# Performance work log

Measured on AMD Instinct MI355X. Metric: run time of the kernel, lower is better.

## Reference

```python
"""Hybrid decoder layer: sandwich-normalised parallel token mixers (chunked causal gMLP spatial gating, MoBA block-sparse attention with T5 relative bias, 4-head cross-attention into memory) merged by per-channel sigmoid gates, followed by a sandwich-normalised SwiGLU FFN.

Inputs: x (BATCH, SEQ, D_MODEL), mem (BATCH, MEM_LEN, D_MODEL), per-layer parameters stacked on a leading DEPTH axis, shared T5 bias table rel_bias (REL_BUCKETS, MOBA_HEADS).
Output: (BATCH, SEQ, D_MODEL).
"""
import math
import jax, jax.numpy as jnp
from jax import lax
import numpy as np

D_MODEL = 1024
BATCH = 16
SEQ = 2048
DEPTH = 1

MEM_LEN = 256
EPS = 1e-6
GMLP_GROUPS = 6
GMLP_GROUP_DIM = 128
GMLP_WIDTH = GMLP_GROUPS * GMLP_GROUP_DIM
CHUNK = 128
MOBA_HEADS = 12
HEAD_DIM = 64
MOBA_WIDTH = MOBA_HEADS * HEAD_DIM
MOBA_BLOCK = 256
MOBA_TOPK = 3
Q_CHUNK = 64
REL_BUCKETS = 32
REL_MAX_DIST = 128
MEM_HEADS = 4
MEM_HEAD_DIM = 128
MEM_WIDTH = MEM_HEADS * MEM_HEAD_DIM
N_BRANCHES = 3
D_FF = -(-8 * D_MODEL // (3 * 256)) * 256
IN_WIDTH = 2 * GMLP_WIDTH + 3 * MOBA_WIDTH + MEM_WIDTH + N_BRANCHES * D_MODEL
NEG = -1e30


def rms_norm(x, g):
    xf = x.astype(jnp.float32)
    y = xf * lax.rsqrt(jnp.mean(xf * xf, axis=-1, keepdims=True) + EPS)
    return (y * g.astype(jnp.float32)).astype(x.dtype)


def layer_norm(x, g, b):
    xf = x.astype(jnp.float32)
    mu = jnp.mean(xf, axis=-1, keepdims=True)
    xc = xf - mu
    y = xc * lax.rsqrt(jnp.mean(xc * xc, axis=-1, keepdims=True) + EPS)
    return (y * g.astype(jnp.float32) + b.astype(jnp.float32)).astype(x.dtype)


def t5_bucket(dist):
    max_exact = REL_BUCKETS // 2
    n = jnp.maximum(dist, 0)
    nf = jnp.maximum(n, 1).astype(jnp.float32)
    large = max_exact + (jnp.log(nf / max_exact) / math.log(REL_MAX_DIST / max_exact)
                         * (REL_BUCKETS - max_exact)).astype(jnp.int32)
    large = jnp.minimum(large, REL_BUCKETS - 1)
    return jnp.where(n < max_exact, n, large)


def gmlp_branch(u, v, ln_g, ln_b, w_s, b_s):
    B, S, _ = v.shape
    u = jax.nn.gelu(u)
    v = layer_norm(jax.nn.gelu(v), ln_g, ln_b)
    vc = v.reshape(B, S // CHUNK, CHUNK, GMLP_GROUPS, GMLP_GROUP_DIM)
    causal = jnp.tril(jnp.ones((CHUNK, CHUNK), dtype=bool))
    ws = jnp.where(causal[None], w_s, jnp.zeros_like(w_s))
    mixed = jnp.einsum('gts,bcsgd->bctgd', ws, vc) + b_s.T[None, None, :, :, None]
    return u * mixed.reshape(B, S, GMLP_WIDTH)


def moba_attention(q, k, v, rel_bias):
    B, H, S, d = q.shape
    n_blk = -(-S // MOBA_BLOCK)
    pad = n_blk * MOBA_BLOCK - S
    kp = jnp.pad(k, ((0, 0), (0, 0), (0, pad), (0, 0)))
    vp = jnp.pad(v, ((0, 0), (0, 0), (0, pad), (0, 0)))
    kb = kp.reshape(B, H, n_blk, MOBA_BLOCK, d)
    vb = vp.reshape(B, H, n_blk, MOBA_BLOCK, d)
    kmean = jnp.mean(kb.astype(jnp.float32), axis=3)
    gate = jnp.einsum('bhsd,bhnd->bhsn', q.astype(jnp.float32), kmean)
    cur = jnp.arange(S) // MOBA_BLOCK
    past = jnp.arange(n_blk)[None, :] < cur[:, None]
    gate = jnp.where(past[None, None], gate, NEG)
    k_sel = min(MOBA_TOPK, n_blk)
    _, idx = lax.top_k(gate, k_sel)

    n_qc = S // Q_CHUNK
    qs = q.reshape(B, H, n_qc, Q_CHUNK, d).transpose(0, 2, 1, 3, 4).reshape(B * n_qc, H, Q_CHUNK, d)
    ids = idx.reshape(B, H, n_qc, Q_CHUNK, k_sel).transpose(0, 2, 1, 3, 4).reshape(B * n_qc, H, Q_CHUNK, k_sel)
    bids = jnp.repeat(jnp.arange(B), n_qc)
    cids = jnp.tile(jnp.arange(n_qc), B)
    bias_h = rel_bias.T.astype(jnp.float32)
    h_ix = jnp.arange(H)
    blk_ar = jnp.arange(MOBA_BLOCK)

    def one_chunk(args):
        qc, ic, b, c = args
        kb_b = kb[b]
        vb_b = vb[b]
        t = c * Q_CHUNK + jnp.arange(Q_CHUNK)
        own = (c * Q_CHUNK) // MOBA_BLOCK
        k_g = kb_b[h_ix[:, None, None], ic]
        v_g = vb_b[h_ix[:, None, None], ic]
        key_pos = ic[..., None] * MOBA_BLOCK + blk_ar
        s_sel = jnp.einsum('hqd,hqknd->hqkn', qc, k_g).astype(jnp.float32)
        s_sel = s_sel + bias_h[h_ix[:, None, None, None], t5_bucket(t[None, :, None, None] - key_pos)]
        valid = ic < own
        s_sel = jnp.where(valid[..., None], s_sel, NEG)
        k_o = lax.dynamic_index_in_dim(kb_b, own, axis=1, keepdims=False)
        v_o = lax.dynamic_index_in_dim(vb_b, own, axis=1, keepdims=False)
        dist_o = t[:, None] - (own * MOBA_BLOCK + blk_ar)[None, :]
        s_own = jnp.einsum('hqd,hnd->hqn', qc, k_o).astype(jnp.float32) + bias_h[:, t5_bucket(dist_o)]
        s_own = jnp.where((dist_o >= 0)[None], s_own, NEG)
        logits = jnp.concatenate([s_sel.reshape(H, Q_CHUNK, k_sel * MOBA_BLOCK), s_own], axis=-1)
        p = jax.nn.softmax(logits, axis=-1)
        p_sel = p[..., :k_sel * MOBA_BLOCK].reshape(H, Q_CHUNK, k_sel, MOBA_BLOCK).astype(v.dtype)
        p_own = p[..., k_sel * MOBA_BLOCK:].astype(v.dtype)
        return jnp.einsum('hqkn,hqknd->hqd', p_sel, v_g) + jnp.einsum('hqn,hnd->hqd', p_own, v_o)

    out = lax.map(one_chunk, (qs, ids, bids, cids))
    return out.reshape(B, n_qc, H, Q_CHUNK, d).transpose(0, 2, 1, 3, 4).reshape(B, H, S, d)


def mem_attention(q, mem_n, w_kv):
    B, M, _ = mem_n.shape
    kv = mem_n @ w_kv
    k, v = jnp.split(kv, 2, axis=-1)
    k = k.reshape(B, M, MEM_HEADS, MEM_HEAD_DIM)
    v = v.reshape(B, M, MEM_HEADS, MEM_HEAD_DIM)
    s = jnp.einsum('bshd,bmhd->bhsm', q, k).astype(jnp.float32) * (MEM_HEAD_DIM ** -0.5)
    p = jax.nn.softmax(s, axis=-1).astype(v.dtype)
    return jnp.einsum('bhsm,bmhd->bshd', p, v)


def setup_inputs(seed: int = 0) -> dict:
    key = jax.random.key(seed)
    ks = jax.random.split(key, 24)
    f32 = jnp.float32

    def nrm(k, shape, scale):
        return jax.random.normal(k, shape, f32) * scale

    def gain(k, shape):
        return 1.0 + 0.05 * jax.random.normal(k, shape, f32)

    L, D = DEPTH, D_MODEL
    return {
        "x": nrm(ks[0], (BATCH, SEQ, D), 1.0),
        "mem": nrm(ks[1], (BATCH, MEM_LEN, D), 1.0),
        "ln_mix_pre": gain(ks[2], (L, D)),
        "ln_mix_post": gain(ks[3], (L, D)),
        "ln_ffn_pre": gain(ks[4], (L, D)),
        "ln_ffn_post": gain(ks[5], (L, D)),
        "ln_mem": gain(ks[6], (L, D)),
        "w_in": nrm(ks[7], (L, D, IN_WIDTH), D ** -0.5),
        "ln_v_gain": gain(ks[8], (L, GMLP_WIDTH)),
        "ln_v_bias": nrm(ks[9], (L, GMLP_WIDTH), 0.05),
        "w_spatial": nrm(ks[10], (L, GMLP_GROUPS, CHUNK, CHUNK), CHUNK ** -0.5),
        "b_spatial": 1.0 + nrm(ks[11], (L, GMLP_GROUPS, CHUNK), 0.1),
        "rel_bias": nrm(ks[12], (REL_BUCKETS, MOBA_HEADS), 0.5),
        "w_mem_kv": nrm(ks[13], (L, D, 2 * MEM_WIDTH), D ** -0.5),
        "w_branch_a": nrm(ks[14], (L, GMLP_WIDTH, D), GMLP_WIDTH ** -0.5),
        "w_branch_b": nrm(ks[15], (L, MOBA_WIDTH, D), MOBA_WIDTH ** -0.5),
        "w_branch_c": nrm(ks[16], (L, MEM_WIDTH, D), MEM_WIDTH ** -0.5),
        "w_out": nrm(ks[17], (L, D, D), D ** -0.5),
        "w_ffn_gate": nrm(ks[18], (L, D, D_FF), D ** -0.5),
        "w_ffn_up": nrm(ks[19], (L, D, D_FF), D ** -0.5),
        "w_ffn_down": nrm(ks[20], (L, D_FF, D), D_FF ** -0.5),
    }


def reference(x, mem, ln_mix_pre, ln_mix_post, ln_ffn_pre, ln_ffn_post, ln_mem, w_in,
              ln_v_gain, ln_v_bias, w_spatial, b_spatial, rel_bias, w_mem_kv,
              w_branch_a, w_branch_b, w_branch_c, w_out, w_ffn_gate, w_ffn_up, w_ffn_down):
    B, S, D = x.shape
    split_at = np.cumsum([GMLP_WIDTH, GMLP_WIDTH, MOBA_WIDTH, MOBA_WIDTH, MOBA_WIDTH, MEM_WIDTH]).tolist()
    for l in range(DEPTH):
        h = rms_norm(x, ln_mix_pre[l])
        proj = h @ w_in[l]
        a_u, a_v, b_q, b_k, b_v, c_q, g_logit = jnp.split(proj, split_at, axis=-1)
        a_out = gmlp_branch(a_u, a_v, ln_v_gain[l], ln_v_bias[l], w_spatial[l], b_spatial[l])
        to_heads = lambda t: t.reshape(B, S, MOBA_HEADS, HEAD_DIM).transpose(0, 2, 1, 3)
        b_att = moba_attention(to_heads(b_q) * (HEAD_DIM ** -0.5), to_heads(b_k), to_heads(b_v), rel_bias)
        b_out = b_att.transpose(0, 2, 1, 3).reshape(B, S, MOBA_WIDTH)
        mem_n = rms_norm(mem, ln_mem[l])
        c_out = mem_attention(c_q.reshape(B, S, MEM_HEADS, MEM_HEAD_DIM), mem_n, w_mem_kv[l]).reshape(B, S, MEM_WIDTH)
        gates = jax.nn.sigmoid(g_logit).reshape(B, S, N_BRANCHES, D)
        merged = (gates[:, :, 0] * (a_out @ w_branch_a[l])
                  + gates[:, :, 1] * (b_out @ w_branch_b[l])
                  + gates[:, :, 2] * (c_out @ w_branch_c[l]))
        x = x + rms_norm(merged @ w_out[l], ln_mix_post[l])
        h2 = rms_norm(x, ln_ffn_pre[l])
        f = (jax.nn.silu(h2 @ w_ffn_gate[l]) * (h2 @ w_ffn_up[l])) @ w_ffn_down[l]
        x = x + rms_norm(f, ln_ffn_post[l])
    return x
```

## Files before the change

kernel.hip:

```cpp
#include <hip/hip_runtime.h>
#include <hip/hip_cooperative_groups.h>
#include <cstdio>
#include <cstdint>
namespace cg = cooperative_groups;

typedef unsigned short bf16;
typedef unsigned v4u __attribute__((ext_vector_type(4)));
typedef float f32x4 __attribute__((ext_vector_type(4)));
#define LAS __attribute__((address_space(3)))
#define GAS __attribute__((address_space(1)))

constexpr int BATCH = 16, SEQ = 2048, DM = 1024, T = BATCH * SEQ;
constexpr int MEMLEN = 256, TM = BATCH * MEMLEN;
constexpr int CHUNK = 128;
constexpr int NH = 12, MBLK = 256, NBLK = SEQ / MBLK;
constexpr int MH = 4;
constexpr int DFF = 2816, INW = 7424;
constexpr float EPS = 1e-6f;
constexpr float LOG2E = 1.4426950408889634f;
constexpr float C2Q = 0.125f * LOG2E;
constexpr float C2M = 0.08838834764831845f * LOG2E;

constexpr size_t MiB = 1u << 20;
constexpr size_t DO_H = 0;
// ... 556 lines not shown
struct AttnTensors { const bf16* Q; const bf16* K; const bf16* V; bf16* O; const float* kmean; const float* relb; };
template<int THRL=8> __device__ __forceinline__ void attn_phase(char*lds,const AttnTensors&T,int vcu,int G){
  for(int p=vcu*3;p<768;p+=G*3){
    for(int i=0;i<3&&p+i<768;++i){ const int pr=p+i, bh=pr>>2, s=pr&3, b=bh/NHEADS, h=bh-b*NHEADS; const float*km=T.kmean+(long)b*8*768+h*64;
      attn_unit<THRL>(b,h,s,T.Q,T.K,T.V,T.O,km,T.relb,lds);
      attn_unit<THRL>(b,h,7-s,T.Q,T.K,T.V,T.O,km,T.relb,lds); } }
}
#undef SBAR
#undef WAIT_BAR
}
namespace mix2 {
typedef short bf16x8 __attribute__((ext_vector_type(8)));
typedef short s16x4 __attribute__((ext_vector_type(4)));
typedef float f32x16 __attribute__((ext_vector_type(16)));
typedef float f32x4v __attribute__((ext_vector_type(4)));
typedef unsigned u32x4 __attribute__((ext_vector_type(4)));
typedef unsigned u32x2 __attribute__((ext_vector_type(2)));
typedef __attribute__((address_space(3))) unsigned char* ldsp;
typedef __attribute__((address_space(3))) const unsigned char* ldscp;
__device__ __forceinline__ int crow(int r, int hi) { return (r & 3) + 8 * (r >> 2) + 4 * hi; }
__device__ __forceinline__ s16x4 vtr(ldscp p) { return __builtin_bit_cast(s16x4, __builtin_amdgcn_ds_read_tr16_b64_v4i16((__attribute__((address_space(3))) s16x4*)p)); }
__device__ __forceinline__ unsigned cvt2(float lo, float hi) { typedef float f2 __attribute__((ext_vector_type(2))); typedef __bf16 b2 __attribute__((ext_vector_type(2))); f2 v = {lo, hi}; b2 b = __builtin_convertvector(v, b2); return __builtin_bit_cast(unsigned, b); }
__device__ __forceinline__ float bflo(unsigned w) { return __uint_as_float(w << 16); }
__device__ __forceinline__ float bfhi(unsigned w) { return __uint_as_float(w & 0xffff0000u); }
#define MFMA32(a, b, c) __builtin_amdgcn_mfma_f32_32x32x16_bf16(a, b, c, 0, 0, 0)

constexpr int G_VN = 1024, G_W = 1024 + 32768;
__device__ __forceinline__ void gmlp_phase(ldsp lds, int wave, int vcu, int G, const bf16* gv, const float* gain, const float* bias, const float* wsp, const float* bsp, bf16* mix) {
    const int lane = (int)__builtin_amdgcn_mbcnt_hi(~0u, __builtin_amdgcn_mbcnt_lo(~0u, 0u)), tid = wave * 64 + lane, r32 = lane & 31, hi = lane >> 5;
    __attribute__((address_space(3))) float* stats = (__attribute__((address_space(3))) float*)lds;
    for (int chunk = vcu; chunk < T / CHUNK; chunk += G) {
        const int base = chunk * CHUNK;
        for (int rr = 0; rr < 16; ++rr) { const int row = wave * 16 + rr;
            const unsigned long long* gp = (const unsigned long long*)(gv + (size_t)(base + row) * 768) + lane;
            float v[12]; float s = 0.f;
#pragma unroll
            for (int j = 0; j < 3; ++j) { const unsigned long long w = gp[64 * j]; const unsigned lo = (unsigned)w, hw = (unsigned)(w >> 32);
                v[4 * j] = bflo(lo); v[4 * j + 1] = bfhi(lo); v[4 * j + 2] = bflo(hw); v[4 * j + 3] = bfhi(hw); s += (v[4 * j] + v[4 * j + 1]) + (v[4 * j + 2] + v[4 * j + 3]); }
            const float mu = wave_sum(s) * (1.f / 768.f); float q = 0.f;
#pragma unroll
            for (int j = 0; j < 12; ++j) { const float d = v[j] - mu; q += d * d; }
            const float rstd = rsqrtf(wave_sum(q) * (1.f / 768.f) + EPS);
            if (lane == 0) { stats[2 * row] = mu; stats[2 * row + 1] = rstd; } }
        __syncthreads();
        for (int g = 0; g < 6; ++g) {
#pragma unroll
            for (int k = 0; k < 4; ++k) { const int id = tid + 512 * k, s = id >> 4, c = id & 15, ch = g * 128 + c * 8;
                const u32x4 w = *(const u32x4*)(gv + (size_t)(base + s) * 768 + ch);
                const f32x4v g0 = *(const f32x4v*)(gain + ch), g1 = *(const f32x4v*)(gain + ch + 4), b0 = *(const f32x4v*)(bias + ch), b1 = *(const f32x4v*)(bias + ch + 4);
                const float mu = stats[2 * s], rs = stats[2 * s + 1];
                u32x4 o;
                o.x = cvt2((bflo(w.x) - mu) * rs * g0[0] + b0[0], (bfhi(w.x) - mu) * rs * g0[1] + b0[1]);
                o.y = cvt2((bflo(w.y) - mu) * rs * g0[2] + b0[2], (bfhi(w.y) - mu) * rs * g0[3] + b0[3]);
                o.z = cvt2((bflo(w.z) - mu) * rs * g1[0] + b1[0], (bfhi(w.z) - mu) * rs * g1[1] + b1[1]);
                o.w = cvt2((bflo(w.w) - mu) * rs * g1[2] + b1[2], (bfhi(w.w) - mu) * rs * g1[3] + b1[3]);
                *(__attribute__((address_space(3))) u32x4*)(lds + G_VN + (c >> 2) * 8192 + s * 64 + (c & 3) * 16) = o;
                const int t = s;
                const f32x4v w0 = *(const f32x4v*)(wsp + (size_t)g * 16384 + t * 128 + c * 8), w1 = *(const f32x4v*)(wsp + (size_t)g * 16384 + t * 128 + c * 8 + 4);
                float wv[8] = {w0[0], w0[1], w0[2], w0[3], w1[0], w1[1], w1[2], w1[3]};
#pragma unroll
                for (int j = 0; j < 8; ++j) if (c * 8 + j > t) wv[j] = 0.f;
                u32x4 ow; ow.x = cvt2(wv[0], wv[1]); ow.y = cvt2(wv[2], wv[3]); ow.z = cvt2(wv[4], wv[5]); ow.w = cvt2(wv[6], wv[7]);
                *(__attribute__((address_space(3))) u32x4*)(lds + G_W + t * 256 + ((c ^ (t & 15)) << 4)) = ow; }
            __syncthreads();
            const int tb = wave & 3, dh = wave >> 2;
            f32x16 acc0 = {}, acc1 = {};
            const int trow = 32 * tb + r32;
            ldscp vb = (ldscp)(lds + G_VN + (2 * dh) * 8192 + (8 * hi + ((lane & 15) >> 2)) * 64 + ((lane >> 4) & 1) * 32 + (lane & 3) * 8);
            for (int ks = 0; ks <= 2 * tb + 1; ++ks) {
                const bf16x8 a = *(__attribute__((address_space(3))) const bf16x8*)(lds + G_W + trow * 256 + (((2 * ks + hi) ^ (trow & 15)) << 4));
                const s16x4 l0 = vtr(vb + ks * 1024), h0 = vtr(vb + ks * 1024 + 256), l1 = vtr(vb + 8192 + ks * 1024), h1 = vtr(vb + 8192 + ks * 1024 + 256);
                const bf16x8 v0 = {l0[0], l0[1], l0[2], l0[3], h0[0], h0[1], h0[2], h0[3]}, v1 = {l1[0], l1[1], l1[2], l1[3], h1[0], h1[1], h1[2], h1[3]};
                acc0 = MFMA32(a, v0, acc0); acc1 = MFMA32(a, v1, acc1);
            }
#pragma unroll
            for (int r = 0; r < 16; ++r) { const int tl = 32 * tb + crow(r, hi); const float bs = bsp[g * CHUNK + tl];
                bf16* mp = mix + (size_t)(base + tl) * 2048 + g * 128 + dh * 64 + r32;
                mp[0] = (bf16)f2bf(bf2f(mp[0]) * (acc0[r] + bs)); mp[32] = (bf16)f2bf(bf2f(mp[32]) * (acc1[r] + bs)); }
            __syncthreads();
        }
    }
}

constexpr int M_V = 65536, M_WS = 131072, M_LDS = 131072 + 2048;
__device__ __forceinline__ void memattn_phase(ldsp lds, int wave, int vcu, int G, bf16* mix, const bf16* memkv) {
    const int lane = (int)__builtin_amdgcn_mbcnt_hi(~0u, __builtin_amdgcn_mbcnt_lo(~0u, 0u)), tid = wave * 64 + lane, r32 = lane & 31, hi = lane >> 5;
    __attribute__((address_space(3))) float* wsf = (__attribute__((address_space(3))) float*)(lds + M_WS) + wave * 64;
    for (int task = vcu; task < BATCH * MH * 4; task += G) {
        const int bh = task >> 2, jq = task & 3, b = bh >> 2, h = bh & 3;
#pragma unroll
        for (int k = 0; k < 8; ++k) { const int id = tid + 512 * k, row = id >> 4, c = id & 15;
            const bf16* src = memkv + (size_t)(b * MEMLEN + row) * 1024 + h * 128 + c * 8;
            const u32x4 kk = *(const u32x4*)src, vv = *(const u32x4*)(src + 512);
            *(__attribute__((address_space(3))) u32x4*)(lds + row * 256 + ((c ^ (row & 15)) << 4)) = kk;
            *(__attribute__((address_space(3))) u32x4*)(lds + M_V + (c >> 2) * 16384 + row * 64 + (c & 3) * 16) = vv; }
        __syncthreads();
        for (int qi = 0; qi < 2; ++qi) {
            const int t0 = b * SEQ + (2 * jq + qi) * 256 + wave * 32;
            bf16x8 qr[8];
#pragma unroll
            for (int d0 = 0; d0 < 8; ++d0) qr[d0] = *(const bf16x8*)(mix + (size_t)(t0 + r32) * 2048 + 1536 + h * 128 + d0 * 16 + hi * 8);
            f32x16 o[4]; o[0] = f32x16{}; o[1] = f32x16{}; o[2] = f32x16{}; o[3] = f32x16{};
            float mrow = -INFINITY, lsum = 0.f;
            ldscp vb = (ldscp)(lds + M_V + (4 * hi + ((lane & 15) >> 2)) * 64 + ((lane >> 4) & 1) * 32 + (lane & 3) * 8);
            for (int kc = 0; kc < 4; ++kc) {
                f32x16 p0 = {}, p1 = {};
                const int krow = kc * 64 + r32;
#pragma unroll
                for (int d0 = 0; d0 < 8; ++d0) { const int sw = ((2 * d0 + hi) ^ (r32 & 15)) << 4;
                    const bf16x8 k0 = *(__attribute__((address_space(3))) const bf16x8*)(lds + krow * 256 + sw), k1 = *(__attribute__((address_space(3))) const bf16x8*)(lds + (krow + 32) * 256 + sw);
                    p0 = MFMA32(k0, qr[d0], p0); p1 = MFMA32(k1, qr[d0], p1); }
                float mx = fmaxf(p0[0], p1[0]);
#pragma unroll
                for (int r = 1; r < 16; ++r) mx = fmaxf(mx, fmaxf(p0[r], p1[r]));
                mx = fmaxf(mx, __shfl_xor(mx, 32));
                const float mn = fmaxf(mrow, mx), alpha = __builtin_amdgcn_exp2f(mrow - mn); mrow = mn;
                float ps = 0.f;
#pragma unroll
                for (int r = 0; r < 16; ++r) { p0[r] = __builtin_amdgcn_exp2f(p0[r] - mn); p1[r] = __builtin_amdgcn_exp2f(p1[r] - mn); ps += p0[r] + p1[r]; }
                lsum = lsum * alpha + ps;
                if (hi == 0) wsf[r32] = alpha;
                u32x4 pw0, pw1, pw2, pw3;
                pw0 = (u32x4){cvt2(p0[0], p0[1]), cvt2(p0[2], p0[3]), cvt2(p0[4], p0[5]), cvt2(p0[6], p0[7])};
                pw1 = (u32x4){cvt2(p0[8], p0[9]), cvt2(p0[10], p0[11]), cvt2(p0[12], p0[13]), cvt2(p0[14], p0[15])};
                pw2 = (u32x4){cvt2(p1[0], p1[1]), cvt2(p1[2], p1[3]), cvt2(p1[4], p1[5]), cvt2(p1[6], p1[7])};
                pw3 = (u32x4){cvt2(p1[8], p1[9]), cvt2(p1[10], p1[11]), cvt2(p1[12], p1[13]), cvt2(p1[14], p1[15])};
                if (kc > 0) {
#pragma unroll
                    for (int r = 0; r < 16; ++r) { const float f = wsf[crow(r, hi)];
#pragma unroll
                        for (int dq = 0; dq < 4; ++dq) o[dq][r] *= f; } }
#pragma unroll
                for (int dq = 0; dq < 4; ++dq) {
#pragma unroll
                    for (int ks = 0; ks < 4; ++ks) { ldscp vp = vb + dq * 16384 + (kc * 64 + ks * 16) * 64;
                        const s16x4 l = vtr(vp), hh = vtr(vp + 512);
                        const bf16x8 vf = {l[0], l[1], l[2], l[3], hh[0], hh[1], hh[2], hh[3]};
                        const u32x4 pa = ks == 0 ? pw0 : (ks == 1 ? pw1 : (ks == 2 ? pw2 : pw3));
                        o[dq] = MFMA32(__builtin_bit_cast(bf16x8, pa), vf, o[dq]); } }
            }
            lsum += __shfl_xor(lsum, 32);
            if (hi == 0) wsf[32 + r32] = 1.0f / lsum;
#pragma unroll
            for (int r = 0; r < 16; ++r) { const float f = wsf[32 + crow(r, hi)];
                bf16* op = mix + (size_t)(t0 + crow(r, hi)) * 2048 + 1536 + h * 128 + r32;
#pragma unroll
                for (int dq = 0; dq < 4; ++dq) op[dq * 32] = (bf16)f2bf(o[dq][r] * f); }
        }
        __syncthreads();
    }
}
#undef MFMA32
}
#ifndef DBG_NAIVE_GMLP
#define DBG_NAIVE_GMLP 0
#endif
#ifndef DBG_NAIVE_MEMATTN
#define DBG_NAIVE_MEMATTN 0
#endif
#ifndef DBG_NAIVE_MOBA
#define DBG_NAIVE_MOBA 0
#endif
#ifndef DBG_P1
#define DBG_P1 3
#endif
constexpr int NWAVES = 8;
constexpr int RING_BYTES = 131072;
constexpr int LDS_BYTES = 147456;

struct Args { const float* in[21]; float* out; unsigned char* ws; int ph_lo, ph_hi; };

__device__ __forceinline__ int opq(int v) { asm volatile("" : "+v"(v)); return v; }
__device__ __forceinline__ int lane_id() { return (int)__builtin_amdgcn_mbcnt_hi(~0u, __builtin_amdgcn_mbcnt_lo(~0u, 0u)); }
struct Frame {
    LAS unsigned char* lds;
    int wave, vcu, G;
};

__device__ __forceinline__ void p0_transpose_item(const float* W, int K, int N, bf16* WT, int ldt, int col_off, int mode, LAS float* scr, int item, int lane) {
    const int nblk = N / 32, kb = item / nblk, nb = item % nblk, k0 = 64 * kb, n0 = 32 * nb;
#pragma unroll 8
    for (int i = 0; i < 32; ++i) { const int kk = 2 * i + (lane >> 5); scr[kk * 33 + (lane & 31)] = W[(size_t)(k0 + kk) * N + n0 + (lane & 31)]; }
    asm volatile("s_waitcnt lgkmcnt(0)" ::: "memory");
    const int c = lane & 7;
    const int rbase = mode ? ((n0 / 128) * 256 + (n0 % 128) + (mode == 2 ? 128 : 0)) : n0;
#pragma unroll
    for (int j = 0; j < 4; ++j) { const int n = (lane >> 3) + 8 * j; const LAS float* s = scr + (8 * c) * 33 + n;
        v4u o; o.x = pk2(s[0 * 33], s[1 * 33]); o.y = pk2(s[2 * 33], s[3 * 33]); o.z = pk2(s[4 * 33], s[5 * 33]); o.w = pk2(s[6 * 33], s[7 * 33]);
        *(v4u*)(WT + (size_t)(rbase + n) * ldt + col_off + k0 + 8 * c) = o; }
    asm volatile("s_waitcnt lgkmcnt(0)" ::: "memory");
}
__device__ __forceinline__ void rms_row_bf16(const float* xrow, const float* g, bf16* orow, int lane_) {
    const int lane = opq(lane_);
    const f32x4* xr = (const f32x4*)xrow + lane;
    f32x4 v[4]; float s = 0.f;
#pragma unroll
    for (int j = 0; j < 4; ++j) { v[j] = xr[64 * j]; s += (v[j].x * v[j].x + v[j].y * v[j].y) + (v[j].z * v[j].z + v[j].w * v[j].w); }
    const float r = rsqrtf(wave_sum(s) * (1.f / DM) + EPS);
    unsigned long long* o8 = (unsigned long long*)orow + lane;
#pragma unroll
    for (int j = 0; j < 4; ++j) { const f32x4 gg = ((const f32x4*)g)[lane + 64 * j];
        o8[64 * j] = (unsigned long long)pk2(v[j].x * r * gg.x, v[j].y * r * gg.y) | ((unsigned long long)pk2(v[j].z * r * gg.z, v[j].w * r * gg.w) << 32); }
}
__device__ __forceinline__ void post_norm_row(const float* xin, const float* y, const float* g1, float* x1out, const float* g2, bf16* h2, int lane_) {
    const int lane = opq(lane_);
    const f32x4* yr = (const f32x4*)y + lane; const f32x4* xr = (const f32x4*)xin + lane;
    f32x4 v[4]; float s = 0.f;
#pragma unroll
    for (int j = 0; j < 4; ++j) { v[j] = yr[64 * j]; s += (v[j].x * v[j].x + v[j].y * v[j].y) + (v[j].z * v[j].z + v[j].w * v[j].w); }
    const float r = rsqrtf(wave_sum(s) * (1.f / DM) + EPS);
    float s2 = 0.f;
#pragma unroll
    for (int j = 0; j < 4; ++j) { const f32x4 gg = ((const f32x4*)g1)[lane + 64 * j]; const f32x4 xx = xr[64 * j];
        v[j] = xx + v[j] * r * gg; ((f32x4*)x1out)[lane + 64 * j] = v[j];
        s2 += (v[j].x * v[j].x + v[j].y * v[j].y) + (v[j].z * v[j].z + v[j].w * v[j].w); }
    if (h2) {
        const float r2 = rsqrtf(wave_sum(s2) * (1.f / DM) + EPS);
        unsigned long long* o8 = (unsigned long long*)h2 + lane;
#pragma unroll
        for (int j = 0; j < 4; ++j) { const f32x4 gg = ((const f32x4*)g2)[lane + 64 * j];
            o8[64 * j] = (unsigned long long)pk2(v[j].x * r2 * gg.x, v[j].y * r2 * gg.y) | ((unsigned long long)pk2(v[j].z * r2 * gg.z, v[j].w * r2 * gg.w) << 32); }
    }
}

__device__ __forceinline__ void gmlp_body(Frame& F, const bf16* gv, const float* gain, const float* bias, const float* wsp, const float* bsp, bf16* mix) {
    LAS float* stats = (LAS float*)F.lds;
    LAS float* vn = (LAS float*)(F.lds + 1024);
    LAS float* wl = (LAS float*)(F.lds + 1024 + 65536);
    const int lane = opq(lane_id()), tid = F.wave * 64 + lane;
    for (int chunk = F.vcu; chunk < T / CHUNK; chunk += F.G) {
        const int base = chunk * CHUNK;
        for (int r = F.wave; r < CHUNK; r += NWAVES) {
            float v[12]; float s = 0.f;
#pragma unroll
            for (int j = 0; j < 12; ++j) { v[j] = bf2f(gv[(size_t)(base + r) * 768 + lane + 64 * j]); s += v[j]; }
            const float mu = wave_sum(s) * (1.f / 768.f); float q = 0.f;
#pragma unroll
            for (int j = 0; j < 12; ++j) { const float d = v[j] - mu; q += d * d; }
            const float rstd = rsqrtf(wave_sum(q) * (1.f / 768.f) + EPS);
            if (lane == 0) { stats[2 * r] = mu; stats[2 * r + 1] = rstd; }
        }
        __syncthreads();
        for (int g = 0; g < 6; ++g) {
            for (int i = tid; i < CHUNK * 128; i += NWAVES * 64) { const int s = i >> 7, d = i & 127, ch = g * 128 + d;
                vn[i] = (bf2f(gv[(size_t)(base + s) * 768 + ch]) - stats[2 * s]) * stats[2 * s + 1] * gain[ch] + bias[ch];
                wl[i] = wsp[(size_t)g * CHUNK * CHUNK + i]; }
            __syncthreads();
            const int d = tid & 127, tq = tid >> 7;
            for (int i = 0; i < 32; ++i) { const int tl = tq + 4 * i; float a = 0.f;
                for (int s = 0; s <= tl; ++s) a += wl[tl * 128 + s] * vn[s * 128 + d];
                a += bsp[g * CHUNK + tl];
                const size_t o = (size_t)(base + tl) * 2048 + g * 128 + d;
                mix[o] = (bf16)f2bf(bf2f(mix[o]) * a); }
            __syncthreads();
        }
    }
}
__device__ __forceinline__ void moba_body(Frame& F, bf16* mix, const bf16* kb, const bf16* vb, const float* kmean, const float* relb) {
    LAS float* lg = (LAS float*)F.lds + F.wave * 1024;
    const int lane = opq(lane_id());
    for (int w = F.vcu * NWAVES + F.wave; w < BATCH * NH * SEQ; w += F.G * NWAVES) {
        const int s = w % SEQ, bh = w / SEQ, h = bh % NH, b = bh / NH;
        const int t = b * SEQ + s, cur = s / MBLK;
        float q[64];
#pragma unroll
        for (int d = 0; d < 64; ++d) q[d] = bf2f(mix[(size_t)t * 2048 + 768 + h * 64 + d]);
        float gt[8];
#pragma unroll
        for (int n = 0; n < 8; ++n) { float a = 0.f;
            if (n < cur) { const float* km = kmean + (size_t)(b * NBLK + n) * 768 + h * 64;
#pragma unroll
                for (int d = 0; d < 64; ++d) a += q[d] * km[d]; }
            gt[n] = a; }
        unsigned sel = 0;
#pragma unroll
        for (int n = 0; n < 8; ++n) if (n < cur) { int rank = 0;
#pragma unroll
            for (int m = 0; m < 8; ++m) if (m < cur && m != n) rank += (gt[m] > gt[n] || (gt[m] == gt[n] && m < n)) ? 1 : 0;
            if (rank < 3) sel |= 1u << n; }
        int nslot = 0; float mx = -INFINITY;
        for (int n = 0; n <= cur; ++n) {
            if (n < cur && !((sel >> n) & 1u)) continue;
#pragma unroll
            for (int i = 0; i < 4; ++i) { const int j = lane + 64 * i, kp = n * MBLK + j, dist = s - kp; float l = -INFINITY;
                if (dist >= 0) { const bf16* kr = kb + (size_t)(b * SEQ + kp) * 768 + h * 64; float a = 0.f;
#pragma unroll
                    for (int d = 0; d < 64; ++d) a += q[d] * bf2f(kr[d]);
                    l = a + relb[t5_bucket(dist) * NH + h] * LOG2E; }
                lg[nslot * 256 + j] = l; mx = fmaxf(mx, l); }
            ++nslot;
        }
        mx = wave_max(mx);
        float sum = 0.f; const int nk = nslot * 256;
        for (int j = lane; j < nk; j += 64) { const float p = exp2f(lg[j] - mx); lg[j] = p; sum += p; }
        sum = wave_sum(sum);
        asm volatile("s_waitcnt lgkmcnt(0)" ::: "memory");
        float o = 0.f; int slot = 0;
        for (int n = 0; n <= cur; ++n) {
            if (n < cur && !((sel >> n) & 1u)) continue;
            const int jmax = (n == cur) ? (s - cur * MBLK + 1) : MBLK;
            for (int j = 0; j < jmax; ++j) o += lg[slot * 256 + j] * bf2f(vb[(size_t)(b * SEQ + n * MBLK + j) * 768 + h * 64 + lane]);
            ++slot;
        }
        mix[(size_t)t * 2048 + 768 + h * 64 + lane] = (bf16)f2bf(o / sum);
        asm volatile("s_waitcnt lgkmcnt(0)" ::: "memory");
    }
}
__device__ __forceinline__ void memattn_body(Frame& F, bf16* mix, const bf16* memkv) {
    LAS float* lg = (LAS float*)(F.lds + 32768) + F.wave * 256;
    const int lane = opq(lane_id());
    for (int w = F.vcu * NWAVES + F.wave; w < BATCH * MH * SEQ; w += F.G * NWAVES) {
        const int s = w % SEQ, bh = w / SEQ, h = bh % MH, b = bh / MH;
        const int t = b * SEQ + s;
        float mx = -INFINITY;
#pragma unroll
        for (int i = 0; i < 4; ++i) { const int m = lane + 64 * i;
            const bf16* kr = memkv + (size_t)(b * MEMLEN + m) * 1024 + h * 128; float a = 0.f;
            for (int d = 0; d < 128; ++d) a += bf2f(mix[(size_t)t * 2048 + 1536 + h * 128 + d]) * bf2f(kr[d]);
            lg[m] = a; mx = fmaxf(mx, a); }
        mx = wave_max(mx);
        float sum = 0.f;
#pragma unroll
        for (int i = 0; i < 4; ++i) { const int m = lane + 64 * i; const float p = exp2f(lg[m] - mx); lg[m] = p; sum += p; }
        sum = wave_sum(sum);
        asm volatile("s_waitcnt lgkmcnt(0)" ::: "memory");
        float o0 = 0.f, o1 = 0.f;
        for (int m = 0; m < MEMLEN; ++m) { const bf16* vr = memkv + (size_t)(b * MEMLEN + m) * 1024 + 512 + h * 128;
            const float p = lg[m]; o0 += p * bf2f(vr[lane]); o1 += p * bf2f(vr[lane + 64]); }
        mix[(size_t)t * 2048 + 1536 + h * 128 + lane] = (bf16)f2bf(o0 / sum);
        mix[(size_t)t * 2048 + 1536 + h * 128 + lane + 64] = (bf16)f2bf(o1 / sum);
        asm volatile("s_waitcnt lgkmcnt(0)" ::: "memory");
    }
}

__global__ void __launch_bounds__(NWAVES * 64, 2) mega_fwd(Args args) {
    extern __shared__ __attribute__((aligned(16))) unsigned char lds_raw[];
    cg::grid_group grid = cg::this_grid();
    Frame F;
    F.lds = (LAS unsigned char*)lds_raw;
    F.wave = __builtin_amdgcn_readfirstlane((int)threadIdx.x >> 6);
    F.G = gridDim.x; { const int bx = blockIdx.x; F.vcu = (F.G % 8 == 0) ? (bx % 8) * (F.G / 8) + bx / 8 : bx; }
    unsigned char* ws = args.ws; unsigned char* dob = (unsigned char*)args.out;
    const float* x = args.in[0]; const float* mem = args.in[1];
    const float *ln_mix_pre = args.in[2], *ln_mix_post = args.in[3], *ln_ffn_pre = args.in[4], *ln_ffn_post = args.in[5], *ln_mem = args.in[6];
    bf16* H = (bf16*)(dob + DO_H); bf16* MERGED = H; bf16* MEMN = (bf16*)(dob + DO_MEMN);
    bf16 *WCAT = (bf16*)(dob + DO_WCAT), *WOUT = (bf16*)(dob + DO_WOUT), *WGU = (bf16*)(dob + DO_WGU), *WD = (bf16*)(dob + DO_WD);
    bf16 *WIN = (bf16*)(ws + WS_WIN), *WKV = (bf16*)(ws + WS_WKV), *MEMKV = (bf16*)(ws + WS_MEMKV), *MIX = (bf16*)(ws + WS_MIX);
    bf16 *GV = (bf16*)(ws + WS_GV), *KB = (bf16*)(ws + WS_KB), *VB = (bf16*)(ws + WS_VB), *GATES = (bf16*)(ws + WS_GATES);
    float* KMEAN = (float*)(ws + WS_KMEAN);
    float *Y = (float*)(ws + WS_Y), *FF = (float*)(ws + WS_F), *X1 = (float*)(ws + WS_X1); bf16 *HID = (bf16*)(ws + WS_HID), *H2 = (bf16*)(ws + WS_H2);
    const int gw = F.vcu * NWAVES + F.wave, NGW = F.G * NWAVES;

#define IN(k) (args.ph_lo <= (k) && (k) < args.ph_hi)
#define SEAM(k) do { if (IN(k) && IN((k) + 1)) grid.sync(); } while (0)
    if (IN(0)) {
        LAS float* scr = (LAS float*)(F.lds + F.wave * 16384);
        const int lane0 = opq(lane_id());
        constexpr int I_IN = 16 * (INW / 32), I_KV = 16 * 32, I_A = 12 * 32, I_C = 8 * 32, I_O = 16 * 32, I_G = 16 * (DFF / 32), I_D = (DFF / 64) * 32;
        constexpr int NITEMS = I_IN + I_KV + 2 * I_A + I_C + I_O + 2 * I_G + I_D;
        for (int it = gw; it < NITEMS; it += NGW) {
            int r = it;
            if (r < I_IN) { p0_transpose_item(args.in[7], 1024, INW, WIN, 1024, 0, 0, scr, r, lane0); continue; } r -= I_IN;
            if (r < I_KV) { p0_transpose_item(args.in[13], 1024, 1024, WKV, 1024, 0, 0, scr, r, lane0); continue; } r -= I_KV;
            if (r < I_A) { p0_transpose_item(args.in[14], 768, 1024, WCAT, 2048, 0, 0, scr, r, lane0); continue; } r -= I_A;
            if (r < I_A) { p0_transpose_item(args.in[15], 768, 1024, WCAT, 2048, 768, 0, scr, r, lane0); continue; } r -= I_A;
            if (r < I_C) { p0_transpose_item(args.in[16], 512, 1024, WCAT, 2048, 1536, 0, scr, r, lane0); continue; } r -= I_C;
            if (r < I_O) { p0_transpose_item(args.in[17], 1024, 1024, WOUT, 1024, 0, 0, scr, r, lane0); continue; } r -= I_O;
            if (r < I_G) { p0_transpose_item(args.in[18], 1024, DFF, WGU, 1024, 0, 1, scr, r, lane0); continue; } r -= I_G;
            if (r < I_G) { p0_transpose_item(args.in[19], 1024, DFF, WGU, 1024, 0, 2, scr, r, lane0); continue; } r -= I_G;
            p0_transpose_item(args.in[20], DFF, 1024, WD, DFF, 0, 0, scr, r, lane0);
        }
        for (int m = gw; m < T; m += NGW) rms_row_bf16(x + (size_t)m * DM, ln_mix_pre, H + (size_t)m * DM, lane0);
        for (int m = gw; m < TM; m += NGW) rms_row_bf16(mem + (size_t)m * DM, ln_mem, MEMN + (size_t)m * DM, lane0);
        for (int i = blockIdx.x * (NWAVES * 64) + F.wave * 64 + lane0; i < BATCH * NBLK * 768; i += F.G * NWAVES * 64) KMEAN[i] = 0.f;
    }
    SEAM(0);
    if (IN(1)) {
        pg8::Gemm g{H, WIN, T, INW, 1024}; pg8::StaticOrder S; S.init(T, INW, F.G, (int)blockIdx.x);
        pg8::EpiProj E{MIX, GV, KB, VB, GATES, KMEAN};
        if (DBG_P1 & 1) pg8::gemm_phase<pg8::EpiProj, pg8::StaticOrder, true, true>(F.lds, g, S, E, F.wave);
        pg8::Gemm g2{MEMN, WKV, TM, 1024, 1024}; pg8::StaticOrder S2; S2.init(TM, 1024, F.G, (int)blockIdx.x);
        pg8::EpiBf16Plain E2{MEMKV, 1024};
        if (DBG_P1 & 2) pg8::gemm_phase<pg8::EpiBf16Plain, pg8::StaticOrder, true, true>(F.lds, g2, S2, E2, F.wave);
    }
    SEAM(1);
    if (IN(2)) {
#if DBG_NAIVE_GMLP
    gmlp_body(F, GV, args.in[8], args.in[9], args.in[10], args.in[11], MIX);
#else
    mix2::gmlp_phase(F.lds, F.wave, F.vcu, F.G, GV, args.in[8], args.in[9], args.in[10], args.in[11], MIX);
#endif
#if DBG_NAIVE_MOBA
    moba_body(F, MIX, KB, VB, KMEAN, args.in[12]);
#else
    { __syncthreads();
      const mattn::AttnTensors AT{(const mattn::bf16*)MIX, (const mattn::bf16*)KB, (const mattn::bf16*)VB, (mattn::bf16*)MIX, KMEAN, args.in[12]};
      mattn::attn_phase<8>((char*)lds_raw, AT, F.vcu, F.G);
      __syncthreads(); }
#endif
#if DBG_NAIVE_MEMATTN
    memattn_body(F, MIX, MEMKV);
#else
    mix2::memattn_phase(F.lds, F.wave, F.vcu, F.G, MIX, MEMKV);
#endif
    }
    SEAM(2);
    if (IN(3)) {
        pg8::Gemm g{MIX, WCAT, T, 1024, 2048}; pg8::StaticOrder S; S.init(T, 1024, F.G, (int)blockIdx.x);
        pg8::EpiMerge E{GATES, MERGED};
        pg8::gemm_phase<pg8::EpiMerge, pg8::StaticOrder, true, true, true>(F.lds, g, S, E, F.wave);
    }
    SEAM(3);
    if (IN(4)) {
        pg8::Gemm g{MERGED, WOUT, T, 1024, 1024}; pg8::StaticOrder S; S.init(T, 1024, F.G, (int)blockIdx.x);
        pg8::EpiF32 E{Y, 1024};
        pg8::gemm_phase<pg8::EpiF32, pg8::StaticOrder, true, true>(F.lds, g, S, E, F.wave);
    }
    SEAM(4);
    if (IN(5)) for (int m = gw; m < T; m += NGW) post_norm_row(x + (size_t)m * DM, Y + (size_t)m * DM, ln_mix_post, X1 + (size_t)m * DM, ln_ffn_pre, H2 + (size_t)m * DM, lane_id());
    SEAM(5);
    if (IN(6)) {
        pg8::Gemm g{H2, WGU, T, 2 * DFF, 1024}; pg8::StaticOrder S; S.init(T, 2 * DFF, F.G, (int)blockIdx.x);
        pg8::EpiSwiGLU E{HID, DFF};
        pg8::gemm_phase<pg8::EpiSwiGLU, pg8::StaticOrder, true, true>(F.lds, g, S, E, F.wave);
    }
    SEAM(6);
    if (IN(7)) {
        pg8::Gemm g{HID, WD, T, 1024, DFF}; pg8::StaticOrder S; S.init(T, 1024, F.G, (int)blockIdx.x);
        pg8::EpiF32 E{FF, 1024};
        pg8::gemm_phase<pg8::EpiF32, pg8::StaticOrder, true, true>(F.lds, g, S, E, F.wave);
    }
    SEAM(7);
    if (IN(8)) for (int m = gw; m < T; m += NGW) post_norm_row(X1 + (size_t)m * DM, FF + (size_t)m * DM, ln_ffn_post, args.out + (size_t)m * DM, nullptr, nullptr, lane_id());
}

extern "C" void kernel_launch(void* const* d_in, const int* in_sizes, int n_in, void* d_out, int out_size, void* d_ws, size_t ws_size, hipStream_t stream) {
    static int grid = 0;
    if (grid == 0) {
        if (n_in != 21 || out_size != T * DM || ws_size < WS_NEED) { fprintf(stderr, "kernel_launch: unexpected shapes (n_in %d out %d ws %zu)\n", n_in, out_size, ws_size); grid = -1; return; }
        int dev = 0, cus = 0, per_cu = 0;
        if (hipGetDevice(&dev) != hipSuccess || hipDeviceGetAttribute(&cus, hipDeviceAttributeMultiprocessorCount, dev) != hipSuccess) { grid = -1; return; }
        if (hipFuncSetAttribute((const void*)mega_fwd, hipFuncAttributeMaxDynamicSharedMemorySize, LDS_BYTES) != hipSuccess) { fprintf(stderr, "kernel_launch: hipFuncSetAttribute failed\n"); grid = -1; return; }
        if (hipOccupancyMaxActiveBlocksPerMultiprocessor(&per_cu, (const void*)mega_fwd, NWAVES * 64, LDS_BYTES) != hipSuccess || per_cu < 1) { fprintf(stderr, "kernel_launch: occupancy query says %d\n", per_cu); per_cu = 1; }
        (void)hipGetLastError();
        grid = cus;
    }
    if (grid < 0) return;
    Args a{};
    for (int i = 0; i < 21; ++i) a.in[i] = (const float*)d_in[i];
    a.out = (float*)d_out; a.ws = (unsigned char*)d_ws;
#ifndef MK_PER_PHASE
#define MK_PER_PHASE 0
#endif
    if (MK_PER_PHASE) {
        for (int p = 0; p < 9; ++p) { a.ph_lo = p; a.ph_hi = p + 1; hipLaunchKernelGGL(mega_fwd, dim3(grid), dim3(NWAVES * 64), LDS_BYTES, stream, a); }
    } else {
        a.ph_lo = 0; a.ph_hi = 9;
        void* kargs[] = {&a};
        hipError_t e = hipLaunchCooperativeKernel((const void*)mega_fwd, dim3(grid), dim3(NWAVES * 64), kargs, LDS_BYTES, stream);
        if (e != hipSuccess) fprintf(stderr, "kernel_launch: cooperative launch failed: %s (grid %d)\n", hipGetErrorString(e), grid);
    }
}
```

Baseline: 1.927 ms.

## Replace cooperative grid.sync with hierarchical per-XCD atomic barrier between phases

Phase seams after the first now use a custom two-level barrier: blocks arrive on per-XCD counters, the last arriver per XCD signals a top-level counter, and generation words release waiters. Block counts per XCD are discovered once after the first grid.sync via posted counts. The aim is to cut the global-atomic contention and latency of cooperative grid.sync on the multi-XCD MI355X. It adds spin loops with timeout escape paths, which risk hangs or silent early exit if the counts are wrong.

Result: faster. 1.789 ms (-7.1%).

```diff
diff --git a/kernel.hip b/kernel.hip
--- a/kernel.hip
+++ b/kernel.hip
@@ -732,6 +732,76 @@
 }
 #undef MFMA32
 }
+typedef GAS unsigned gu32;
+#define RLX_AGENT __ATOMIC_RELAXED, __HIP_MEMORY_SCOPE_AGENT
+#define XB_TMO      128
+#define XB_XCNT(j)  (256  + 64 * (j))
+#define XB_XSUB(j)  (1280 + 64 * (j))
+#define XB_XGEN(j)  (2304 + 64 * (j))
+#define XB_TOP      3328
+#define XB_TOPGEN   3392
+#define XCD_BAR_WORDS 3456
+#define XB_SPIN_CAP (1u << 18)
+
+__device__ __forceinline__ unsigned xb_ld(unsigned* p)              { return __hip_atomic_load(p, __ATOMIC_RELAXED, __HIP_MEMORY_SCOPE_AGENT); }
+__device__ __forceinline__ unsigned xb_add(unsigned* p, unsigned v) { return __hip_atomic_fetch_add(p, v, __ATOMIC_RELAXED, __HIP_MEMORY_SCOPE_AGENT); }
+__device__ __forceinline__ unsigned xb_xcc_id() { return (unsigned)__builtin_amdgcn_s_getreg((3 << 11) | 20) & 0xFu; }
+#define XB_SPIN(cond, bar) do { unsigned _sp = 0; while (cond) { __builtin_amdgcn_s_sleep(1); \
+    if ((++_sp & 255u) == 0u) { if (xb_ld(&(bar)[XB_TMO])) break; if (_sp > XB_SPIN_CAP) { atomicAdd(&(bar)[XB_TMO], 1u); break; } } } } while (0)
+
+struct XcdBarrier {
+    unsigned* bar; unsigned x;
+    volatile LAS unsigned* st;
+};
+
+__device__ __forceinline__ int xb_lane() { return (int)__builtin_amdgcn_mbcnt_hi(~0u, __builtin_amdgcn_mbcnt_lo(~0u, 0u)); }
+__device__ __forceinline__ XcdBarrier xcd_barrier_post(unsigned* bar, volatile LAS unsigned* st, int wave_id) {
+    XcdBarrier b; b.bar = bar; b.x = xb_xcc_id(); b.st = st;
+    if (wave_id == 0 && xb_lane() == 0) (void)xb_add(&bar[XB_XCNT(b.x)], 1u);
+    return b;
+}
+__device__ __forceinline__ void xcd_barrier_complete(unsigned* bar, unsigned x, unsigned& nloc, unsigned& nx) {
+    const unsigned G = gridDim.x * gridDim.y * gridDim.z;
+    unsigned sum, cnt, mine, sp = 0u;
+    for (;;) {
+        sum = 0u; cnt = 0u; mine = 0u;
+#pragma unroll
+        for (unsigned j = 0; j < 16; ++j) { const unsigned c = xb_ld(&bar[XB_XCNT(j)]); sum += c; cnt += (c > 0u) ? 1u : 0u; mine = (j == x) ? c : mine; }
+        if (sum == G) break;
+        __builtin_amdgcn_s_sleep(1);
+        if ((++sp & 255u) == 0u) { if (xb_ld(&bar[XB_TMO])) break; if (sp > XB_SPIN_CAP) { atomicAdd(&bar[XB_TMO], 1u); break; } }
+    }
+    nloc = mine > 0u ? mine : 1u; nx = cnt > 0u ? cnt : 1u;
+}
+
+__device__ __forceinline__ void xcd_barrier(const XcdBarrier& b, int wave_id) {
+    asm volatile("s_waitcnt vmcnt(0)" ::: "memory");
+    __syncthreads();
+    if (wave_id == 0 && xb_lane() == 0) {
+        unsigned* bar = b.bar;
+        __builtin_amdgcn_s_waitcnt(0);
+        unsigned nloc = b.st[0], nx = b.st[1];
+        if (nloc == 0u) { xcd_barrier_complete(bar, b.x, nloc, nx); b.st[0] = nloc; b.st[1] = nx; }
+        const unsigned old = xb_add(&bar[XB_XSUB(b.x)], 1u);
+        const unsigned gen = old / nloc;
+        if (old + 1u == (gen + 1u) * nloc) {
+            __builtin_amdgcn_fence(__ATOMIC_RELEASE, "agent");
+            asm volatile("s_waitcnt vmcnt(0)" ::: "memory");
+            const unsigned og = xb_add(&bar[XB_TOP], 1u);
+            const unsigned tg = og / nx;
+            if (og + 1u == (tg + 1u) * nx) xb_add(&bar[XB_TOPGEN], 1u);
+            else XB_SPIN(xb_ld(&bar[XB_TOPGEN]) == tg, bar);
+            __builtin_amdgcn_fence(__ATOMIC_ACQUIRE, "agent");
+            xb_add(&bar[XB_XGEN(b.x)], 1u);
+            asm volatile("s_waitcnt vmcnt(0)" ::: "memory");
+        } else {
+            XB_SPIN(xb_ld(&bar[XB_XGEN(b.x)]) == gen, bar);
+            __builtin_amdgcn_fence(__ATOMIC_ACQUIRE, "agent");
+            asm volatile("s_waitcnt vmcnt(0)" ::: "memory");
+        }
+    }
+    __syncthreads();
+}
 #ifndef DBG_NAIVE_GMLP
 #define DBG_NAIVE_GMLP 0
 #endif
@@ -930,9 +1000,14 @@
     float* KMEAN = (float*)(ws + WS_KMEAN);
     float *Y = (float*)(ws + WS_Y), *FF = (float*)(ws + WS_F), *X1 = (float*)(ws + WS_X1); bf16 *HID = (bf16*)(ws + WS_HID), *H2 = (bf16*)(ws + WS_H2);
     const int gw = F.vcu * NWAVES + F.wave, NGW = F.G * NWAVES;
+    volatile LAS unsigned* MISC = (volatile LAS unsigned*)(F.lds + (LDS_BYTES - 64));
+    if (F.wave == 0 && lane_id() == 0) { MISC[0] = 0u; MISC[1] = 0u; }
+    __syncthreads();
+    unsigned* barw = (unsigned*)(ws + WS_CTL) + 4096;
+    XcdBarrier bar; bar.bar = barw; bar.x = 0; bar.st = MISC;
 
 #define IN(k) (args.ph_lo <= (k) && (k) < args.ph_hi)
-#define SEAM(k) do { if (IN(k) && IN((k) + 1)) grid.sync(); } while (0)
+#define SEAM(k) do { if (IN(k) && IN((k) + 1)) { if ((k) == 0) { grid.sync(); bar = xcd_barrier_post(barw, MISC, F.wave); } else xcd_barrier(bar, F.wave); } } while (0)
     if (IN(0)) {
         LAS float* scr = (LAS float*)(F.lds + F.wave * 16384);
         const int lane0 = opq(lane_id());
@@ -952,6 +1027,7 @@
         }
         for (int m = gw; m < T; m += NGW) rms_row_bf16(x + (size_t)m * DM, ln_mix_pre, H + (size_t)m * DM, lane0);
         for (int m = gw; m < TM; m += NGW) rms_row_bf16(mem + (size_t)m * DM, ln_mem, MEMN + (size_t)m * DM, lane0);
+        if (blockIdx.x == 0) for (int i = F.wave * 64 + lane0; i < XCD_BAR_WORDS; i += NWAVES * 64) barw[i] = 0u;
         for (int i = blockIdx.x * (NWAVES * 64) + F.wave * 64 + lane0; i < BATCH * NBLK * 768; i += F.G * NWAVES * 64) KMEAN[i] = 0.f;
     }
     SEAM(0);
```
